# Optimization experiments

Measured on AMD Instinct MI355X. Metric: run time of the kernel, lower is better.

## Reference

```python
"""Hybrid bidirectional encoder trunk, DEPTH consecutive layers.

Each layer: sandwich RMSNorm -> ONE combined input projection whose columns are
partitioned among four parallel head groups (A: differential attention, B: multi-head
latent attention, C: GQA with qk-RMSNorm and 2-D axial rotary, D: LongNet dilated
sliding-window attention) -> head-group outputs concatenated -> ONE output projection
-> post RMSNorm -> residual add; then sandwich-normed dense SwiGLU FFN. A T5 relative
position bias table (32 buckets, one column per head of A and D) is shared by all layers.
All mixers are bidirectional.

Inputs: x (BATCH, SEQ, D_MODEL) float32; per-layer weights stacked on a leading DEPTH axis.
Output: (BATCH, SEQ, D_MODEL).
"""
import math
import jax
import jax.numpy as jnp
from jax import lax
import numpy as np

D_MODEL = 2048
BATCH = 1
SEQ = 16384
DEPTH = 4

HEAD_DIM = 128
HEADS_PER_MIXER = D_MODEL // HEAD_DIM // 4
D_MIX = 4 * HEADS_PER_MIXER * HEAD_DIM
Q_BLOCK = 128
GRID_W = 64
NORM_EPS = 1e-6
ROPE_THETA = 10000.0

A_HEADS = HEADS_PER_MIXER
A_HALF = HEAD_DIM // 2
B_HEADS = HEADS_PER_MIXER
B_Q_RANK = 512
B_KV_RANK = 256
B_NOPE = 128
B_ROPE = 64
B_V = HEAD_DIM
C_HEADS = HEADS_PER_MIXER
C_KV_HEADS = C_HEADS // 2
D_HEADS = HEADS_PER_MIXER
D_PATTERNS = ((128, 1), (512, 4), (2048, 16))
D_PAD = max(w // 2 for w, _ in D_PATTERNS)

REL_BUCKETS = 32
REL_MAX_DIST = 1024
REL_HEADS = A_HEADS + D_HEADS

FFN_HIDDEN = -(-(8 * D_MODEL) // (3 * 256)) * 256

A_W = A_HEADS * HEAD_DIM
C_QW = C_HEADS * HEAD_DIM
C_KVW = C_KV_HEADS * HEAD_DIM
D_W = D_HEADS * HEAD_DIM
IN_SIZES = (A_W, A_W, A_W, B_Q_RANK, B_KV_RANK, B_ROPE, C_QW, C_KVW, C_KVW, D_W, D_W, D_W)
IN_COLS = sum(IN_SIZES)
SPLIT_POINTS = tuple(sum(IN_SIZES[:i + 1]) for i in range(len(IN_SIZES) - 1))


def _rmsnorm(x, g):
    xf = x.astype(jnp.float32)
    y = xf * lax.rsqrt(jnp.mean(xf * xf, axis=-1, keepdims=True) + NORM_EPS)
    return (y * g.astype(jnp.float32)).astype(x.dtype)


def _rope_cos_sin(pos, dim):
    inv = ROPE_THETA ** (-jnp.arange(0, dim, 2, dtype=jnp.float32) / dim)
    ang = pos.astype(jnp.float32)[:, None] * inv[None, :]
    return jnp.cos(ang), jnp.sin(ang)


def _apply_rope(x, cos, sin):
    half = x.shape[-1] // 2
    x1 = x[..., :half].astype(jnp.float32)
    x2 = x[..., half:].astype(jnp.float32)
    c = cos[None, :, None, :]
    s = sin[None, :, None, :]
    return jnp.concatenate([x1 * c - x2 * s, x2 * c + x1 * s], axis=-1).astype(x.dtype)


def _axial_rope(x, cos_r, sin_r, cos_c, sin_c):
    half = x.shape[-1] // 2
    return jnp.concatenate([_apply_rope(x[..., :half], cos_r, sin_r),
                            _apply_rope(x[..., half:], cos_c, sin_c)], axis=-1)


def _t5_bucket(rel):
    half = REL_BUCKETS // 2
    max_exact = half // 2
    ret = jnp.where(rel > 0, half, 0)
    n = jnp.abs(rel)
    nf = jnp.maximum(n, max_exact).astype(jnp.float32)
    large = max_exact + (jnp.log(nf / max_exact) / math.log(REL_MAX_DIST / max_exact)
                         * (half - max_exact)).astype(jnp.int32)
    large = jnp.minimum(large, half - 1)
    return ret + jnp.where(n < max_exact, n, large)


def _blocked_attention(q, k, v):
    b, s, hq, dq = q.shape
    hk = k.shape[2]
    g = hq // hk
    nb = s // Q_BLOCK
    scale = dq ** -0.5
    qblocks = jnp.swapaxes(q.reshape(b, nb, Q_BLOCK, hk, g, dq), 0, 1)

    def block(qb):
        logits = jnp.einsum('bqhgd,bkhd->bhgqk', qb, k).astype(jnp.float32) * scale
        p = jax.nn.softmax(logits, axis=-1)
        return jnp.einsum('bhgqk,bkhd->bqhgd', p.astype(v.dtype), v)

    o = lax.map(block, qblocks)
    return jnp.swapaxes(o, 0, 1).reshape(b, s, hq, v.shape[-1])


def _diff_attention(q, k, v, lam, bias_table):
    b, s = q.shape[0], q.shape[1]
    nb = s // Q_BLOCK
    scale = A_HALF ** -0.5
    kpos = jnp.arange(s, dtype=jnp.int32)
    qblocks = jnp.swapaxes(q.reshape(b, nb, Q_BLOCK, A_HEADS, 2, A_HALF), 0, 1)
    starts = jnp.arange(nb, dtype=jnp.int32) * Q_BLOCK

    def block(args):
        qb, start = args
        qpos = start + jnp.arange(Q_BLOCK, dtype=jnp.int32)
        bias = bias_table[_t5_bucket(kpos[None, :] - qpos[:, None])].astype(jnp.float32)
        logits = jnp.einsum('bqhmd,bkhmd->bmhqk', qb, k).astype(jnp.float32) * scale
        logits = logits + jnp.transpose(bias, (2, 0, 1))[None, None]
        p = jax.nn.softmax(logits, axis=-1)
        w = p[:, 0] - lam * p[:, 1]
        return jnp.einsum('bhqk,bkhd->bqhd', w.astype(v.dtype), v)

    o = lax.map(block, (qblocks, starts))
    return jnp.swapaxes(o, 0, 1).reshape(b, s, A_HEADS, HEAD_DIM)


def _dilated_offsets():
    rows = []
    for w, r in D_PATTERNS:
        n = (w // 2) // r
        rows.append(np.arange(-n, n + 1, dtype=np.int32) * r)
    return jnp.asarray(np.stack(rows))


def _dilated_attention(q, k, v, bias_table):
    b, s, h, d = q.shape
    nb = s // Q_BLOCK
    scale = d ** -0.5
    offs = _dilated_offsets()
    bias = jnp.transpose(bias_table[_t5_bucket(offs)], (0, 2, 1)).astype(jnp.float32)
    pad = ((0, 0), (D_PAD, D_PAD), (0, 0), (0, 0))
    kp = jnp.pad(k, pad)
    vp = jnp.pad(v, pad)
    qblocks = jnp.swapaxes(q.reshape(b, nb, Q_BLOCK, h, d), 0, 1)
    starts = jnp.arange(nb, dtype=jnp.int32) * Q_BLOCK

    def block(args):
        qb, start = args
        qpos = start + jnp.arange(Q_BLOCK, dtype=jnp.int32)
        kpos = qpos[:, None, None] + offs[None]
        valid = (kpos >= 0) & (kpos < s)
        kg = kp[:, kpos + D_PAD]
        vg = vp[:, kpos + D_PAD]
        logits = jnp.einsum('bqhd,bqpjhd->bqphj', qb, kg).astype(jnp.float32) * scale + bias[None, None]
        logits = jnp.where(valid[None, :, :, None, :], logits, -jnp.inf)
        lse = jax.nn.logsumexp(logits, axis=-1)
        p = jnp.exp(logits - lse[..., None])
        o = jnp.einsum('bqphj,bqpjhd->bqphd', p.astype(v.dtype), vg)
        alpha = jax.nn.softmax(lse, axis=2)
        return jnp.einsum('bqph,bqphd->bqhd', alpha.astype(v.dtype), o)

    o = lax.map(block, (qblocks, starts))
    return jnp.swapaxes(o, 0, 1).reshape(b, s, h, d)


def setup_inputs(seed: int = 0) -> dict:
    key = jax.random.key(seed)
    ks = jax.random.split(key, 18)
    f32 = jnp.float32

    def nrm(k, shape, scale):
        return jax.random.normal(k, shape, f32) * scale

    def gain(k, shape):
        return 1.0 + 0.02 * jax.random.normal(k, shape, f32)

    return {
        'x': nrm(ks[0], (BATCH, SEQ, D_MODEL), 1.0),
        'rel_bias': nrm(ks[1], (REL_BUCKETS, REL_HEADS), 0.5),
        'norm_mix_pre': gain(ks[2], (DEPTH, D_MODEL)),
        'norm_mix_post': gain(ks[3], (DEPTH, D_MODEL)),
        'norm_ffn_pre': gain(ks[4], (DEPTH, D_MODEL)),
        'norm_ffn_post': gain(ks[5], (DEPTH, D_MODEL)),
        'w_in': nrm(ks[6], (DEPTH, D_MODEL, IN_COLS), D_MODEL ** -0.5),
        'diff_lambda': nrm(ks[7], (DEPTH, 4, A_HALF), 0.1),
        'diff_subln': gain(ks[8], (DEPTH, HEAD_DIM)),
        'mla_q_norm': gain(ks[9], (DEPTH, B_Q_RANK)),
        'mla_kv_norm': gain(ks[10], (DEPTH, B_KV_RANK)),
        'mla_w_uq': nrm(ks[11], (DEPTH, B_Q_RANK, B_HEADS * (B_NOPE + B_ROPE)), B_Q_RANK ** -0.5),
        'mla_w_ukv': nrm(ks[12], (DEPTH, B_KV_RANK, B_HEADS * (B_NOPE + B_V)), B_KV_RANK ** -0.5),
        'gqa_q_norm': gain(ks[13], (DEPTH, HEAD_DIM)),
        'gqa_k_norm': gain(ks[14], (DEPTH, HEAD_DIM)),
        'w_out': nrm(ks[15], (DEPTH, D_MIX, D_MODEL), D_MIX ** -0.5),
        'w_gate_up': nrm(ks[16], (DEPTH, D_MODEL, 2 * FFN_HIDDEN), D_MODEL ** -0.5),
        'w_down': nrm(ks[17], (DEPTH, FFN_HIDDEN, D_MODEL), FFN_HIDDEN ** -0.5),
    }


def reference(x, rel_bias, norm_mix_pre, norm_mix_post, norm_ffn_pre, norm_ffn_post, w_in,
              diff_lambda, diff_subln, mla_q_norm, mla_kv_norm, mla_w_uq, mla_w_ukv,
              gqa_q_norm, gqa_k_norm, w_out, w_gate_up, w_down):
    b, s, _ = x.shape
    rows = s // GRID_W
    pos = jnp.arange(s, dtype=jnp.int32)
    row_idx = jnp.repeat(jnp.arange(rows, dtype=jnp.int32), GRID_W)
    col_idx = pos % GRID_W
    cos_1d, sin_1d = _rope_cos_sin(pos, B_ROPE)
    cos_r, sin_r = _rope_cos_sin(row_idx, HEAD_DIM // 2)
    cos_c, sin_c = _rope_cos_sin(col_idx, HEAD_DIM // 2)
    bias_a = rel_bias[:, :A_HEADS]
    bias_d = rel_bias[:, A_HEADS:]

    for l in range(DEPTH):
        h = _rmsnorm(x, norm_mix_pre[l])
        (a_q, a_k, a_v, b_cq, b_ckv, b_kpe, c_q, c_k, c_v, d_q, d_k, d_v) = jnp.split(
            h @ w_in[l], SPLIT_POINTS, axis=-1)

        lam_init = 0.8 - 0.6 * math.exp(-0.3 * l)
        lv = diff_lambda[l].astype(jnp.float32)
        lam = jnp.exp(jnp.sum(lv[0] * lv[1])) - jnp.exp(jnp.sum(lv[2] * lv[3])) + lam_init
        o_a = _diff_attention(a_q.reshape(b, s, A_HEADS, 2, A_HALF),
                              a_k.reshape(b, s, A_HEADS, 2, A_HALF),
                              a_v.reshape(b, s, A_HEADS, HEAD_DIM), lam, bias_a)
        o_a = _rmsnorm(o_a, diff_subln[l]) * (1.0 - lam_init)

        q_b = (_rmsnorm(b_cq, mla_q_norm[l]) @ mla_w_uq[l]).reshape(b, s, B_HEADS, B_NOPE + B_ROPE)
        kv_b = (_rmsnorm(b_ckv, mla_kv_norm[l]) @ mla_w_ukv[l]).reshape(b, s, B_HEADS, B_NOPE + B_V)
        q_b = jnp.concatenate([q_b[..., :B_NOPE], _apply_rope(q_b[..., B_NOPE:], cos_1d, sin_1d)], axis=-1)
        k_pe = jnp.broadcast_to(_apply_rope(b_kpe[:, :, None, :], cos_1d, sin_1d), (b, s, B_HEADS, B_ROPE))
        k_b = jnp.concatenate([kv_b[..., :B_NOPE], k_pe], axis=-1)
        o_b = _blocked_attention(q_b, k_b, kv_b[..., B_NOPE:])

        q_c = _axial_rope(_rmsnorm(c_q.reshape(b, s, C_HEADS, HEAD_DIM), gqa_q_norm[l]), cos_r, sin_r, cos_c, sin_c)
        k_c = _axial_rope(_rmsnorm(c_k.reshape(b, s, C_KV_HEADS, HEAD_DIM), gqa_k_norm[l]), cos_r, sin_r, cos_c, sin_c)
        o_c = _blocked_attention(q_c, k_c, c_v.reshape(b, s, C_KV_HEADS, HEAD_DIM))

        o_d = _dilated_attention(d_q.reshape(b, s, D_HEADS, HEAD_DIM),
                                 d_k.reshape(b, s, D_HEADS, HEAD_DIM),
                                 d_v.reshape(b, s, D_HEADS, HEAD_DIM), bias_d)

        mix = jnp.concatenate([o_a, o_b, o_c, o_d], axis=2).reshape(b, s, D_MIX)
        x = x + _rmsnorm(mix @ w_out[l], norm_mix_post[l])

        h = _rmsnorm(x, norm_ffn_pre[l])
        gate, up = jnp.split(h @ w_gate_up[l], 2, axis=-1)
        x = x + _rmsnorm((jax.nn.silu(gate) * up) @ w_down[l], norm_ffn_post[l])
    return x
```

## Files before the change

### kernel.hip

```cpp
#include <hip/hip_runtime.h>
#include <hip/hip_cooperative_groups.h>
#include <cstdio>
#include <cstdint>
namespace cg = cooperative_groups;

#ifndef MK_MULTI
#define MK_MULTI 0
#endif
#ifndef MK_PHMASK
#define MK_PHMASK 0xFFFFF
#endif
#define PHON(k) constexpr (((MK_PHMASK) >> (k)) & 1)
#ifndef MK_DUP_GEMM
#define MK_DUP_GEMM 1
#endif
#ifndef MK_DUP_ATT
#define MK_DUP_ATT 1
#endif

typedef unsigned short bf16_t;
typedef short bf16x8 __attribute__((ext_vector_type(8)));
typedef short s16x4 __attribute__((ext_vector_type(4)));
typedef float f32x2 __attribute__((ext_vector_type(2)));
typedef float f32x4 __attribute__((ext_vector_type(4)));
typedef float f32x16 __attribute__((ext_vector_type(16)));
typedef unsigned u32x2 __attribute__((ext_vector_type(2)));
typedef unsigned u32x4 __attribute__((ext_vector_type(4)));
#define LAS __attribute__((address_space(3)))

constexpr int S = 16384, DM = 2048, DEPTH = 4, NPROJ = 4928, LDP = 5120, FF = 5632, NGU = 2 * FF;
constexpr float EPS = 1e-6f;
constexpr int C_AQ = 0, C_AK = 512, C_AV = 1024, C_BCQ = 1536, C_BCKV = 2048, C_BKPE = 2304, C_CQ = 2368, C_CK = 2880, C_CV = 3136, C_DQ = 3392, C_DK = 3904, C_DV = 4416;
constexpr int TOFF = 1408, TBLN = 2824;

constexpr size_t MiB = 1u << 20;
constexpr size_t WS_PAR = 0, WS_TBLA = 1 * MiB, WS_TBLD = 1 * MiB + 65536, WS_COS = 2 * MiB, WS_SIN = 4 * MiB;
constexpr size_t WS_W = 8 * MiB, LW = 96 * MiB;
constexpr size_t W_IN = 0, W_UQ = 20 * MiB, W_UKV = 21 * MiB, W_OUT = 22 * MiB, W_GU = 30 * MiB, W_D = 74 * MiB;
constexpr size_t WS_H = 392 * MiB, WS_PROJ = 456 * MiB, WS_CQN = 616 * MiB, WS_CKVN = 632 * MiB, WS_KPE = 640 * MiB, WS_QC = 642 * MiB, WS_KC = 658 * MiB;
constexpr size_t WS_QB = 666 * MiB, WS_KVB = 690 * MiB, WS_MIX = 722 * MiB, WS_Y = 786 * MiB, WS_HID = 914 * MiB, WS_TMP = 1090 * MiB, WS_END = 1122 * MiB;

constexpr int LDS_BYTES = 163840;

__device__ __forceinline__ float bf2f(unsigned short b) { return __uint_as_float(((unsigned)b) << 16); }
__device__ __forceinline__ unsigned f2bf(float f) { unsigned u = __float_as_uint(f); return (u + 0x7fffu + ((u >> 16) & 1u)) >> 16; }
__device__ __forceinline__ unsigned pk2(float lo, float hi) { return f2bf(lo) | (f2bf(hi) << 16); }
__device__ __forceinline__ unsigned cvt_pk_bf16(float lo, float hi) { unsigned r; asm volatile("v_cvt_pk_bf16_f32 %0, %1, %2" : "=v"(r) : "v"(lo), "v"(hi)); return r; }
__device__ __forceinline__ int lane_id_v() { int l; asm volatile("v_mbcnt_lo_u32_b32 %0, -1, 0\n\tv_mbcnt_hi_u32_b32 %0, -1, %0" : "=v"(l)); return l; }
template <int M> __device__ __forceinline__ float swz_xor(float v) { return __int_as_float(__builtin_amdgcn_ds_swizzle(__float_as_int(v), (M << 10) | 0x1f)); }
__device__ __forceinline__ float wave_sum(float v) {
    v += swz_xor<1>(v); v += swz_xor<2>(v); v += swz_xor<4>(v); v += swz_xor<8>(v); v += swz_xor<16>(v);
    auto rr = __builtin_amdgcn_permlane32_swap(__float_as_uint(v), __float_as_uint(v), false, false);
    return __uint_as_float(rr[0]) + __uint_as_float(rr[1]);
}

namespace pg8 {
constexpr int BM = 256, BK = 64, HALF = 128, HTB = HALF * BK * 2, STAGE_BYTES = 8 * HTB, NXCD = 8, WGM = 8;
__host__ __device__ __forceinline__ int lds_byte(int r, int c) { const int st = (r >> 4) * 2 + (c >> 5), rr = r & 15, cc = c & 31, ob = rr * 64 + cc * 2; return st * 1024 + (ob ^ (((ob >> 9) & 1) << 5)); }
__host__ __device__ __forceinline__ void stage_rc(int b, int& R, int& C) { const int st = b / 1024, sb = b % 1024, swz = sb ^ (((sb >> 9) & 1) << 5); R = (st >> 1) * 16 + swz / 64; C = (st & 1) * 32 + (swz % 64) / 2; }
__host__ __device__ __forceinline__ int perm32(int rho) { const int n = rho >> 4, i = rho & 15; return 8 * (i >> 2) + 4 * n + (i & 3); }

struct Unit { int pm, pn; };
struct Gemm { const bf16_t* A; const bf16_t* Bt; int M, N, K; };

// ... 207 lines not shown
#pragma unroll
  for (int r = 0; r < 16; ++r) p0[r] = __builtin_amdgcn_exp2f(p0[r]);
}
__device__ __forceinline__ void finishSM(f32x16& p0, f32x16& p1, float alpha, float& l_reg, bf16x8& pa0, bf16x8& pa1, bf16x8& pa2, bf16x8& pa3) {
#pragma unroll
  for (int r = 0; r < 16; ++r) p1[r] = __builtin_amdgcn_exp2f(p1[r]);
  float ps = 0;
#pragma unroll
  for (int r = 0; r < 16; ++r) ps += p0[r];
#pragma unroll
  for (int r = 0; r < 16; ++r) ps += p1[r];
  { auto rr = __builtin_amdgcn_permlane32_swap(__float_as_uint(ps), __float_as_uint(ps), false, false);
    ps = __uint_as_float(rr[0]) + __uint_as_float(rr[1]); }
  l_reg = l_reg * alpha + ps;
#define PK4(P, BASE, OUT) do { unsigned a0 = cvtpk(P[BASE + 0], P[BASE + 1]), a1 = cvtpk(P[BASE + 2], P[BASE + 3]);   \
    unsigned b0 = cvtpk(P[BASE + 4], P[BASE + 5]), b1 = cvtpk(P[BASE + 6], P[BASE + 7]);                              \
    auto r0 = __builtin_amdgcn_permlane32_swap(a0, b0, false, false); auto r1 = __builtin_amdgcn_permlane32_swap(a1, b1, false, false); \
    u32x4 w = {r0[0], r1[0], r0[1], r1[1]}; OUT = *reinterpret_cast<bf16x8*>(&w); } while (0)
  PK4(p0, 0, pa0); PK4(p0, 8, pa1); PK4(p1, 0, pa2); PK4(p1, 8, pa3);
#undef PK4
}
template <int NDQ, int NQL>
__device__ __forceinline__ void qkt(f32x16& p0, f32x16& p1, const f32x16& negm, const char* Ks, const bf16x8* qr, const char* qls, int r32, int hi) {
  constexpr int ROWB = NDQ * 32, NQR = NDQ - NQL;
#pragma unroll
  for (int d0 = 0; d0 < NDQ; ++d0) { const int cb = (d0 * 16 + hi * 8) * 2;
    bf16x8 b0 = *reinterpret_cast<const bf16x8*>(Ks + r32 * ROWB + (cb ^ ((r32 & 7) << 4)));
    bf16x8 b1 = *reinterpret_cast<const bf16x8*>(Ks + (32 + r32) * ROWB + (cb ^ ((r32 & 7) << 4)));
    bf16x8 q;
    if constexpr (NQL > 0) { if (d0 < NQR) q = qr[d0 < NQR ? d0 : 0]; else q = *reinterpret_cast<const bf16x8*>(qls + (d0 - NQR) * 1024); }
    else q = qr[d0];
    if (d0 == 0) { p0 = __builtin_amdgcn_mfma_f32_32x32x16_bf16(b0, q, negm, 0, 0, 0); p1 = __builtin_amdgcn_mfma_f32_32x32x16_bf16(b1, q, negm, 0, 0, 0); }
    else { p0 = __builtin_amdgcn_mfma_f32_32x32x16_bf16(b0, q, p0, 0, 0, 0); p1 = __builtin_amdgcn_mfma_f32_32x32x16_bf16(b1, q, p1, 0, 0, 0); } }
}
__device__ __forceinline__ int v_st(int k, int c) { const int kk = (k & ~0xC) | ((k & 4) << 1) | ((k & 8) >> 1); return ((kk >> 3) * 4 + (c >> 5)) * 512 + ((kk & 7) * 32 + (c & 31)) * 2; }
__device__ __forceinline__ int v_rd_base(int lane) { return ((lane & 3) << 3) | (((lane >> 2) & 3) << 6) | (((lane >> 4) & 1) << 5) | (((lane >> 5) & 1) << 8); }
constexpr int v_rd_off(int d0, int ks, int half) { return d0 * 512 + ks * 4096 + half * 2048; }
template <int OFF> __device__ __forceinline__ s16x4 tr_read(int vb) {
  s16x4 r; asm volatile("ds_read_b64_tr_b16 %0, %1 offset:%2" : "=&v"(r) : "v"(vb), "i"(OFF) : "memory"); return r;
}
template <int D0> __device__ __forceinline__ void pv_one(f32x16& od, int vb, bf16x8 pa0, bf16x8 pa1, bf16x8 pa2, bf16x8 pa3) {
  const s16x4 l0 = tr_read<v_rd_off(D0, 0, 0)>(vb), h0 = tr_read<v_rd_off(D0, 0, 1)>(vb), l1 = tr_read<v_rd_off(D0, 1, 0)>(vb), h1 = tr_read<v_rd_off(D0, 1, 1)>(vb);
  const s16x4 l2 = tr_read<v_rd_off(D0, 2, 0)>(vb), h2 = tr_read<v_rd_off(D0, 2, 1)>(vb), l3 = tr_read<v_rd_off(D0, 3, 0)>(vb), h3 = tr_read<v_rd_off(D0, 3, 1)>(vb);
  asm volatile("s_waitcnt lgkmcnt(0)" ::: "memory"); SBAR();
#define PK(L, H) (bf16x8){L[0], L[1], L[2], L[3], H[0], H[1], H[2], H[3]}
  od = __builtin_amdgcn_mfma_f32_32x32x16_bf16(pa0, PK(l0, h0), od, 0, 0, 0);
  od = __builtin_amdgcn_mfma_f32_32x32x16_bf16(pa1, PK(l1, h1), od, 0, 0, 0);
  od = __builtin_amdgcn_mfma_f32_32x32x16_bf16(pa2, PK(l2, h2), od, 0, 0, 0);
  od = __builtin_amdgcn_mfma_f32_32x32x16_bf16(pa3, PK(l3, h3), od, 0, 0, 0);
#undef PK
}
// ... 26 lines not shown
#pragma unroll
    for (int d0 = NDQ - NQL; d0 < 8; ++d0) *reinterpret_cast<bf16x8*>(qls + (d0 - (NDQ - NQL)) * 1024) = *reinterpret_cast<const bf16x8*>(Qw + d0 * 16);
    const int qrow = q0 + wid * QBLK + r32;
#pragma unroll
    for (int pr = 0; pr < 2; ++pr) {
      const bf16x8 xa = *reinterpret_cast<const bf16x8*>(Qw + (8 + pr) * 16), xb = *reinterpret_cast<const bf16x8*>(Qw + (10 + pr) * 16);
      const float* cp = cosp + (size_t)qrow * 32 + pr * 16 + hi * 8; const float* sp = sinp + (size_t)qrow * 32 + pr * 16 + hi * 8;
      const f32x4 c0 = *(const f32x4*)cp, c1 = *(const f32x4*)(cp + 4), s0 = *(const f32x4*)sp, s1 = *(const f32x4*)(sp + 4);
      float ya[8], yb[8];
#pragma unroll
      for (int t = 0; t < 8; ++t) { const float x1 = bf2f((unsigned short)xa[t]), x2 = bf2f((unsigned short)xb[t]); const float c = t < 4 ? c0[t & 3] : c1[t & 3], sn = t < 4 ? s0[t & 3] : s1[t & 3];
        ya[t] = x1 * c - x2 * sn; yb[t] = x2 * c + x1 * sn; }
      u32x4 wa = {pk2(ya[0], ya[1]), pk2(ya[2], ya[3]), pk2(ya[4], ya[5]), pk2(ya[6], ya[7])}, wb = {pk2(yb[0], yb[1]), pk2(yb[2], yb[3]), pk2(yb[4], yb[5]), pk2(yb[6], yb[7])};
      *reinterpret_cast<u32x4*>(qls + (8 + pr - (NDQ - NQL)) * 1024) = wa; *reinterpret_cast<u32x4*>(qls + (10 + pr - (NDQ - NQL)) * 1024) = wb; }
  } else {
#pragma unroll
  for (int d0 = NDQ - NQL; d0 < NDQ; ++d0) *reinterpret_cast<bf16x8*>(qls + (d0 - (NDQ - NQL)) * 1024) = *reinterpret_cast<const bf16x8*>(Qw + d0 * 16);
  }
  const int sr = tid >> 4, sc = (tid & 15) * 8, vst0 = v_st(sr, sc), vst1 = v_st(32 + sr, sc);
  const int sr8 = tid >> 3, sc8 = (tid & 7) * 8;
  const int vb0 = (int)(uintptr_t)V_lds + v_rd_base(lane);
  const int qlane = q0 + wid * QBLK + r32;
  struct { bf16x8 vs0, vs1, ks0, ks1, ks2; } sr_[SDEPTH];
#define KSWZ(row, colB) ((row) * ROWB + ((colB) ^ (((row) & 7) << 4)))
#define SLOAD(i, k0) do { sr_[i].vs0 = *reinterpret_cast<const bf16x8*>(&Vh[(long)((k0) + sr) * ldv + sc]); sr_[i].vs1 = *reinterpret_cast<const bf16x8*>(&Vh[(long)((k0) + 32 + sr) * ldv + sc]); \
    if constexpr (NDQ == 4) { sr_[i].ks0 = *reinterpret_cast<const bf16x8*>(&Kh[(long)((k0) + sr8) * ldk + sc8]); } \
    else { sr_[i].ks0 = *reinterpret_cast<const bf16x8*>(&Kh[(long)((k0) + sr) * ldk + sc]); sr_[i].ks1 = *reinterpret_cast<const bf16x8*>(&Kh[(long)((k0) + 32 + sr) * ldk + sc]); \
      if constexpr (NDQ == 12) { sr_[i].ks2 = *reinterpret_cast<const bf16x8*>(&K2[(long)((k0) + sr8) * ldk2 + sc8]); } } } while (0)
#define SWRITE(b, i) do { *(bf16x8*)(V_lds + (b) * SHM_V + vst0) = sr_[i].vs0; *(bf16x8*)(V_lds + (b) * SHM_V + vst1) = sr_[i].vs1; \
    if constexpr (NDQ == 4) { *(bf16x8*)(K_lds + (b) * SHM_K + KSWZ(sr8, sc8 * 2)) = sr_[i].ks0; } \
    else { *(bf16x8*)(K_lds + (b) * SHM_K + KSWZ(sr, sc * 2)) = sr_[i].ks0; *(bf16x8*)(K_lds + (b) * SHM_K + KSWZ(32 + sr, sc * 2)) = sr_[i].ks1; \
      if constexpr (NDQ == 12) { *(bf16x8*)(K_lds + (b) * SHM_K + KSWZ(sr8, 256 + sc8 * 2)) = sr_[i].ks2; } } } while (0)
#define SWAIT() do { if constexpr (SDEPTH == 2) { if constexpr (NDQ == 4) asm volatile("s_waitcnt vmcnt(3)" ::: "memory"); else if constexpr (NDQ == 8) asm volatile("s_waitcnt vmcnt(4)" ::: "memory"); else asm volatile("s_waitcnt vmcnt(5)" ::: "memory"); } \
    else asm volatile("s_waitcnt vmcnt(0)" ::: "memory"); } while (0)
#define RESC(a) do { if (__any((a) < 1.f)) { if (hi == 0) al_l[r32] = (a); asm volatile("s_waitcnt lgkmcnt(0)" ::: "memory"); \
    _Pragma("unroll") for (int d = 0; d < 4; ++d) _Pragma("unroll") for (int r = 0; r < 16; ++r) o[d][r] *= al_l[crow(r, hi)]; } } while (0)
#define BIASADD(P0, P1, kt0) do { if constexpr (BIAS) { const int dlo_ = (kt0) - q0 - 255, dhi_ = (kt0) + 63 - q0; \
    if (!(dlo_ >= 1024) && !(dhi_ <= -1024)) { const float* tb_ = tbl_l + ((kt0) - qlane + TOFF + 4 * hi); \
      _Pragma("unroll") for (int r = 0; r < 16; ++r) { P0[r] += tb_[(r & 3) + 8 * (r >> 2)]; P1[r] += tb_[32 + (r & 3) + 8 * (r >> 2)]; } } } } while (0)
#define NEGM_UPD(kt0) do { float nmj_ = -mC; if constexpr (BIAS) { const int dlo_ = (kt0) - q0 - 255, dhi_ = (kt0) + 63 - q0; if (dlo_ >= 1024) nmj_ += cb_hi; else if (dhi_ <= -1024) nmj_ += cb_lo; } \
    if (__any(nmj_ != nm_cur)) { nm_cur = nmj_; _Pragma("unroll") for (int r = 0; r < 16; ++r) negm[r] = nmj_; } } while (0)
  f32x16 pA0, pA1, pB0, pB1; float alA, alB; bf16x8 pa0, pa1, pa2, pa3; const int NT = nkeys / KVBLK;
  constexpr int SE = 0, SO = SDEPTH - 1;
  SLOAD(SE, kbeg); asm volatile("s_waitcnt vmcnt(0)" ::: "memory"); SWRITE(0, SE); __syncthreads();
  NEGM_UPD(kbeg); qkt<NDQ, NQL>(pA0, pA1, negm, K_lds, qr, qls, r32, hi); BIASADD(pA0, pA1, kbeg); partialSM<true>(pA0, pA1, mC, alA);
  SLOAD(SO, kbeg + KVBLK); if constexpr (SDEPTH == 2) { if (2 < NT) SLOAD(SE, kbeg + 2 * KVBLK); }
  SWAIT(); SWRITE(1, SO); __syncthreads();
// ... 41 lines not shown
#pragma unroll
    for (int r = 0; r < 16; ++r) { const int orow = crow(r, hi); float v[4]; float ss = 0.f;
#pragma unroll
      for (int d0 = 0; d0 < 4; ++d0) { v[d0] = Tw[orow * 128 + d0 * 32 + r32] - lam * (o[d0][r] * rli[r]); ss += v[d0] * v[d0]; }
      ss += swz_xor<1>(ss); ss += swz_xor<2>(ss); ss += swz_xor<4>(ss); ss += swz_xor<8>(ss); ss += swz_xor<16>(ss);
      const float rs = rsqrtf(ss * (1.0f / 128.0f) + EPS);
#pragma unroll
      for (int d0 = 0; d0 < 4; ++d0) Ow[(long)orow * ldo + d0 * 32 + r32] = (bf16_t)f2bf(v[d0] * rs * sg[d0]); }
  }
#undef KSWZ
#undef SLOAD
#undef SWRITE
#undef SWAIT
#undef RESC
#undef BIASADD
#undef NEGM_UPD
}

template <int M>
__device__ __forceinline__ void qkt_map(f32x16& p0, f32x16& p1, const char* Ks, const char* qls, int r32, int hi) {
  p0 = f32x16{}; p1 = f32x16{};
#pragma unroll
  for (int d0 = 0; d0 < 4; ++d0) { const int cb = (M * 64 + d0 * 16 + hi * 8) * 2;
    bf16x8 b0 = *reinterpret_cast<const bf16x8*>(Ks + r32 * 256 + (cb ^ ((r32 & 7) << 4)));
    bf16x8 b1 = *reinterpret_cast<const bf16x8*>(Ks + (32 + r32) * 256 + (cb ^ ((r32 & 7) << 4)));
    bf16x8 q = *reinterpret_cast<const bf16x8*>(qls + (M * 4 + d0) * 1024);
    p0 = __builtin_amdgcn_mfma_f32_32x32x16_bf16(b0, q, p0, 0, 0, 0);
    p1 = __builtin_amdgcn_mfma_f32_32x32x16_bf16(b1, q, p1, 0, 0, 0);
    if (d0 == 1) SBAR(); }
}
__device__ __forceinline__ void softmax_tile(f32x16& p0, f32x16& p1, float& m, float& l, float& alpha, float cb, bf16x8& pa0, bf16x8& pa1, bf16x8& pa2, bf16x8& pa3) {
  float pmax = p0[0];
#pragma unroll
  for (int r = 1; r < 16; ++r) pmax = fmaxf(pmax, p0[r]);
#pragma unroll
  for (int r = 0; r < 16; ++r) pmax = fmaxf(pmax, p1[r]);
  { auto rr = __builtin_amdgcn_permlane32_swap(__float_as_uint(pmax), __float_as_uint(pmax), false, false);
    pmax = fmaxf(__uint_as_float(rr[0]), __uint_as_float(rr[1])); }
  pmax += cb;
  float mn;
  if (__builtin_expect(__all(pmax - m <= THR2), 1)) { mn = m; alpha = 1.f; }
  else { mn = fmaxf(m, pmax); alpha = __builtin_amdgcn_exp2f(m - mn); m = mn; }
  const float off = cb - mn;
#pragma unroll
  for (int r = 0; r < 16; ++r) p0[r] = __builtin_amdgcn_exp2f(p0[r] + off);
#pragma unroll
  for (int r = 0; r < 16; ++r) p1[r] = __builtin_amdgcn_exp2f(p1[r] + off);
  float ps = 0;
// ... 26 lines not shown
  oa = __builtin_amdgcn_mfma_f32_32x32x16_bf16(pa3, v3, oa, 0, 0, 0);
  ob = __builtin_amdgcn_mfma_f32_32x32x16_bf16(pb3, v3, ob, 0, 0, 0);
#undef PK
}
__device__ __forceinline__ void attn_unit_A2(const bf16_t* __restrict__ Qb, int ldq, const bf16_t* __restrict__ Kh, int ldk, const bf16_t* __restrict__ Vh, int ldv, int nkeys, int q0,
                                             const float* __restrict__ tblg, float cb_lo, float cb_hi, bf16_t* __restrict__ Obf, int ldo, float lam, const float* __restrict__ subln, float post, char* lds, const int wave0) {
  constexpr int ROWB = 256, SHM_K = 64 * ROWB;
  int tid_ = wave0 * 64 + lane_id_v();
  const int tid = tid_, wid = tid >> 6, lane = tid & 63, r32 = lane & 31, hi = lane >> 5;
  char* V_lds = lds; char* K_lds = lds + LDS_K_OFF;
  float* ws = (float*)(lds + LDS_WS_OFF) + wid * 64; float* sl0 = ws; float* sl1 = ws + 32;
  float* tbl_l = (float*)(lds + LDS_TBL_OFF);
  char* qls = lds + LDS_Q_OFF + wid * 8192 + lane * 16;
  __syncthreads();
  for (int i = tid; i < TBLN; i += 512) tbl_l[i] = tblg[i];
  { const bf16_t* Qw = Qb + (long)(wid * QBLK + r32) * ldq + hi * 8;
#pragma unroll
    for (int i = 0; i < 8; ++i) *reinterpret_cast<bf16x8*>(qls + i * 1024) = *reinterpret_cast<const bf16x8*>(Qw + i * 16); }
  float m0 = -1e30f, m1 = -1e30f, l0 = 0.f, l1 = 0.f; f32x16 oa[4] = {}, ob[4] = {};
  const int sr = tid >> 4, sc = (tid & 15) * 8, vst0 = v_st(sr, sc), vst1 = v_st(32 + sr, sc);
  const int vb0 = (int)(uintptr_t)V_lds + v_rd_base(lane);
  const int qlane = q0 + wid * QBLK + r32;
  bf16x8 vs0, vs1, ks0, ks1;
#define KSWZ(row, colB) ((row) * ROWB + ((colB) ^ (((row) & 7) << 4)))
#define SLOAD2(k0) do { vs0 = *reinterpret_cast<const bf16x8*>(&Vh[(long)((k0) + sr) * ldv + sc]); vs1 = *reinterpret_cast<const bf16x8*>(&Vh[(long)((k0) + 32 + sr) * ldv + sc]); \
    ks0 = *reinterpret_cast<const bf16x8*>(&Kh[(long)((k0) + sr) * ldk + sc]); ks1 = *reinterpret_cast<const bf16x8*>(&Kh[(long)((k0) + 32 + sr) * ldk + sc]); } while (0)
#define SWRITE2(b) do { *(bf16x8*)(V_lds + (b) * SHM_V + vst0) = vs0; *(bf16x8*)(V_lds + (b) * SHM_V + vst1) = vs1; \
    *(bf16x8*)(K_lds + (b) * SHM_K + KSWZ(sr, sc * 2)) = ks0; *(bf16x8*)(K_lds + (b) * SHM_K + KSWZ(32 + sr, sc * 2)) = ks1; } while (0)
#define RESC2(O, SL, a) do { if (__any((a) < 1.f)) { if (hi == 0) SL[r32] = (a); asm volatile("s_waitcnt lgkmcnt(0)" ::: "memory"); \
    _Pragma("unroll") for (int d = 0; d < 4; ++d) _Pragma("unroll") for (int r = 0; r < 16; ++r) O[d][r] *= SL[crow(r, hi)]; } } while (0)
  const int NT = nkeys / KVBLK;
  SLOAD2(0); asm volatile("s_waitcnt vmcnt(0)" ::: "memory"); SWRITE2(0); __syncthreads();
  for (int j = 0; j < NT; ++j) {
    const int b = j & 1, kt0 = j * KVBLK;
    const int dlo_ = kt0 - q0 - 255, dhi_ = kt0 + 63 - q0;
    float cb = 0.f; const bool nearb = !(dlo_ >= 1024) && !(dhi_ <= -1024);
    if (dlo_ >= 1024) cb = cb_hi; else if (dhi_ <= -1024) cb = cb_lo;
    const float* tb_ = tbl_l + (kt0 - qlane + TOFF + 4 * hi);
    f32x16 s0, s1; bf16x8 pa0, pa1, pa2, pa3; float al0, al1;
    const int vb = vb0 + b * (int)SHM_V;
    qkt_map<0>(s0, s1, K_lds + b * SHM_K, qls, r32, hi);
    SBAR();
    if (nearb) {
#pragma unroll
      for (int r = 0; r < 8; ++r) { s0[r] += tb_[(r & 3) + 8 * (r >> 2)]; s1[r] += tb_[32 + (r & 3) + 8 * (r >> 2)]; }
      SBAR();
#pragma unroll
// ... 118 lines not shown
}

__device__ __forceinline__ void head_norm_axial(const bf16_t* __restrict__ src, bf16_t* __restrict__ dst, const float* __restrict__ g, const float* __restrict__ COS, const float* __restrict__ SIN, int row, int t, float oscale) {
    float v[8];
#pragma unroll
    for (int s = 0; s < 4; ++s) { const unsigned w = *(const unsigned*)(src + 32 * s + 2 * t); v[2 * s] = bf2f((unsigned short)(w & 0xffff)); v[2 * s + 1] = bf2f((unsigned short)(w >> 16)); }
    float ss = 0.f;
#pragma unroll
    for (int i = 0; i < 8; ++i) ss += v[i] * v[i];
    ss += swz_xor<1>(ss); ss += swz_xor<2>(ss); ss += swz_xor<4>(ss); ss += swz_xor<8>(ss);
    const float rs = rsqrtf(ss * (1.0f / 128.0f) + EPS);
#pragma unroll
    for (int s = 0; s < 4; ++s) { v[2 * s] *= rs * oscale * g[32 * s + 2 * t]; v[2 * s + 1] *= rs * oscale * g[32 * s + 2 * t + 1]; }
    const int pr = row >> 6, pc = row & 63;
    float o[8];
#pragma unroll
    for (int e = 0; e < 2; ++e) { const int i = 2 * t + e;
        { const float c = COS[pr * 32 + i], s = SIN[pr * 32 + i]; const float x1 = v[e], x2 = v[2 + e]; o[e] = x1 * c - x2 * s; o[2 + e] = x2 * c + x1 * s; }
        { const float c = COS[pc * 32 + i], s = SIN[pc * 32 + i]; const float x1 = v[4 + e], x2 = v[6 + e]; o[4 + e] = x1 * c - x2 * s; o[6 + e] = x2 * c + x1 * s; } }
#pragma unroll
    for (int s = 0; s < 4; ++s) *(unsigned*)(dst + 32 * s + 2 * t) = pk2(o[2 * s], o[2 * s + 1]);
}

struct Args { const float* in[18]; float* out; unsigned char* ws; int ph_lo, ph_hi; };

__global__ void __launch_bounds__(512, 2) mega_fwd(Args args) {
    extern __shared__ __attribute__((aligned(16))) unsigned char lds[];
    const int G = gridDim.x, bid = blockIdx.x, NGW = G * 8;
    const int wave0 = __builtin_amdgcn_readfirstlane((int)threadIdx.x >> 6);
    typedef const __attribute__((address_space(4))) Args* KArgP;
    LAS unsigned char* ldsl = (LAS unsigned char*)lds;
#define x_in (kap->in[0])
#define rel_bias (kap->in[1])
#define norm_mix_pre (kap->in[2])
#define norm_mix_post (kap->in[3])
#define norm_ffn_pre (kap->in[4])
#define norm_ffn_post (kap->in[5])
#define w_in (kap->in[6])
#define diff_lambda (kap->in[7])
#define diff_subln (kap->in[8])
#define mla_q_norm (kap->in[9])
#define mla_kv_norm (kap->in[10])
#define mla_w_uq (kap->in[11])
#define mla_w_ukv (kap->in[12])
#define gqa_q_norm (kap->in[13])
#define gqa_k_norm (kap->in[14])
#define w_out (kap->in[15])
#define w_gate_up (kap->in[16])
#define w_down (kap->in[17])
#define xres (kap->out)
#define ws (kap->ws)
#define PAR ((float*)(ws + WS_PAR))
#define TBLA ((float*)(ws + WS_TBLA))
#define TBLD ((float*)(ws + WS_TBLD))
#define COS ((float*)(ws + WS_COS))
#define SIN ((float*)(ws + WS_SIN))
#define H ((bf16_t*)(ws + WS_H))
#define PROJ ((bf16_t*)(ws + WS_PROJ))
#define CQN ((bf16_t*)(ws + WS_CQN))
#define CKVN ((bf16_t*)(ws + WS_CKVN))
#define KPE ((bf16_t*)(ws + WS_KPE))
#define QC ((bf16_t*)(ws + WS_QC))
#define KC ((bf16_t*)(ws + WS_KC))
#define QB ((bf16_t*)(ws + WS_QB))
#define KVB ((bf16_t*)(ws + WS_KVB))
#define MIX ((bf16_t*)(ws + WS_MIX))
#define Y ((bf16_t*)(ws + WS_Y))
#define HID ((bf16_t*)(ws + WS_HID))
#define TMP ((float*)(ws + WS_TMP))
#define wl (ws + WS_W + (size_t)l * LW)

    const int lo = args.ph_lo, hi_ph = args.ph_hi; int ph = 0;
#define PH_BEGIN if (ph >= lo && ph < hi_ph) { KArgP kap = (KArgP)__builtin_amdgcn_kernarg_segment_ptr(); asm volatile("" : "+s"(kap)); \
    int tid_ = wave0 * 64 + lane_id_v(); const int tid = tid_, lane = tid & 63, wave = __builtin_amdgcn_readfirstlane(tid >> 6), gw = bid * 8 + wave; (void)lane; (void)gw;
#define PH_END } if (ph >= lo && ph + 1 < hi_ph) { cg::this_grid().sync(); } ++ph;

    PH_BEGIN
    if PHON(0) {
        LAS float* scr = (LAS float*)(ldsl + wave * 16384);
        for (int l = 0; l < DEPTH; ++l) {
            transpose_matrix<2>(w_in + (size_t)l * DM * NPROJ, DM, NPROJ, (bf16_t*)(wl + W_IN), scr, lane, gw, NGW);
            transpose_matrix<3>(mla_w_uq + (size_t)l * 512 * 768, 512, 768, (bf16_t*)(wl + W_UQ), scr, lane, gw, NGW);
            transpose_matrix<0>(mla_w_ukv + (size_t)l * 256 * 1024, 256, 1024, (bf16_t*)(wl + W_UKV), scr, lane, gw, NGW);
            transpose_matrix<0>(w_out + (size_t)l * DM * DM, DM, DM, (bf16_t*)(wl + W_OUT), scr, lane, gw, NGW);
            transpose_matrix<1>(w_gate_up + (size_t)l * DM * NGU, DM, NGU, (bf16_t*)(wl + W_GU), scr, lane, gw, NGW);
            transpose_matrix<0>(w_down + (size_t)l * FF * DM, FF, DM, (bf16_t*)(wl + W_D), scr, lane, gw, NGW);
            { u32x4* z = (u32x4*)((bf16_t*)(wl + W_IN) + (size_t)NPROJ * DM); const int n16 = (LDP - NPROJ) * DM * 2 / 16;
              for (int i = bid * 512 + tid; i < n16; i += G * 512) z[i] = (u32x4){0u, 0u, 0u, 0u}; }
        }
        const int gt = bid * 512 + tid, NT_ = G * 512;
        for (int i = gt; i < 4 * TBLN; i += NT_) { const int h = i / TBLN, d = (i % TBLN) - TOFF; const int b = t5_bucket(d);
            TBLA[i] = rel_bias[b * 8 + h] * 1.4426950408889634f;
            const int n = d < 0 ? -d : d; int mult = (n <= 64 ? 1 : 0) + (((n & 3) == 0 && n <= 256) ? 1 : 0) + (((n & 15) == 0 && n <= 1024) ? 1 : 0);
            TBLD[i] = mult ? (rel_bias[b * 8 + 4 + h] + logf((float)mult)) * 1.4426950408889634f : -1e30f; }
        for (int i = gt; i < S * 32; i += NT_) { const int pos = i >> 5, f = i & 31;
            const float inv = (float)pow(10000.0, -(double)(2 * f) / 64.0); const float ang = (float)pos * inv;
            COS[i] = (float)cos((double)ang); SIN[i] = (float)sin((double)ang); }
        if (bid == 0 && tid < DEPTH) { const float* lv = diff_lambda + tid * 256; float s1 = 0.f, s2 = 0.f;
// ... 138 lines not shown
#undef QB
#undef KVB
#undef MIX
#undef Y
#undef HID
#undef TMP
#undef wl

constexpr int N_PHASES = 1 + DEPTH * 9;

extern "C" void kernel_launch(void* const* d_in, const int* in_sizes, int n_in, void* d_out, int out_size, void* d_ws, size_t ws_size, hipStream_t stream) {
    static int grid = 0;
    if (grid == 0) {
        if (n_in != 18 || in_sizes[0] != S * DM || out_size != S * DM || ws_size < WS_END) {
            fprintf(stderr, "kernel_launch: unexpected shapes (n_in %d, in0 %d, out %d, ws %zu < %zu)\n", n_in, n_in > 0 ? in_sizes[0] : -1, out_size, ws_size, (size_t)WS_END); grid = -1; return; }
        int dev = 0, cus = 0, per_cu = 0;
        if (hipGetDevice(&dev) != hipSuccess || hipDeviceGetAttribute(&cus, hipDeviceAttributeMultiprocessorCount, dev) != hipSuccess) { grid = -1; return; }
        if (hipFuncSetAttribute((const void*)mega_fwd, hipFuncAttributeMaxDynamicSharedMemorySize, LDS_BYTES) != hipSuccess) { fprintf(stderr, "kernel_launch: hipFuncSetAttribute failed\n"); grid = -1; return; }
        if (hipOccupancyMaxActiveBlocksPerMultiprocessor(&per_cu, (const void*)mega_fwd, 512, LDS_BYTES) != hipSuccess || per_cu < 1) { fprintf(stderr, "kernel_launch: occupancy query says %d\n", per_cu); per_cu = 1; }
        (void)hipGetLastError();
        grid = cus;
    }
    if (grid < 0) return;
    Args a{};
    for (int i = 0; i < 18; ++i) a.in[i] = (const float*)d_in[i];
    a.out = (float*)d_out; a.ws = (unsigned char*)d_ws;
#if MK_MULTI
    for (int p = 0; p < N_PHASES; ++p) { a.ph_lo = p; a.ph_hi = p + 1; hipLaunchKernelGGL(mega_fwd, dim3(grid), dim3(512), LDS_BYTES, stream, a); }
#else
    a.ph_lo = 0; a.ph_hi = N_PHASES;
    void* kargs[] = {&a};
    hipError_t e = hipLaunchCooperativeKernel((const void*)mega_fwd, dim3(grid), dim3(512), kargs, LDS_BYTES, stream);
    if (e != hipSuccess) fprintf(stderr, "kernel_launch: cooperative launch failed: %s (grid %d)\n", hipGetErrorString(e), grid);
#endif
}
```

Before: 16.11 ms.

## Replace cooperative grid sync with hierarchical per-XCD atomic barrier and widen K swizzle

Replaces cg::this_grid().sync() between phases (except the first) with a custom two-level barrier: blocks first arrive at a per-XCD counter, then one leader per XCD arrives at a top-level counter, with generation words and spin timeouts, and the counters are zeroed by a memset before each launch. This is meant to cut the cost of the 36 grid-wide barriers by reducing cross-die atomic contention. Separately, the LDS XOR swizzle for K tiles is widened from 3 to 4 row bits when the head dimension is 128, to reduce bank conflicts. The custom barrier adds risk from its memory ordering and timeout logic, and it relies on the XCC id register.

```diff
diff --git a/kernel.hip b/kernel.hip
--- a/kernel.hip
+++ b/kernel.hip
@@ -35,11 +35,13 @@
 
 constexpr size_t MiB = 1u << 20;
 constexpr size_t WS_PAR = 0, WS_TBLA = 1 * MiB, WS_TBLD = 1 * MiB + 65536, WS_COS = 2 * MiB, WS_SIN = 4 * MiB;
+constexpr size_t WS_BAR = 6 * MiB, WS_BAR_BYTES = 16384;
 constexpr size_t WS_W = 8 * MiB, LW = 96 * MiB;
 constexpr size_t W_IN = 0, W_UQ = 20 * MiB, W_UKV = 21 * MiB, W_OUT = 22 * MiB, W_GU = 30 * MiB, W_D = 74 * MiB;
 constexpr size_t WS_H = 392 * MiB, WS_PROJ = 456 * MiB, WS_CQN = 616 * MiB, WS_CKVN = 632 * MiB, WS_KPE = 640 * MiB, WS_QC = 642 * MiB, WS_KC = 658 * MiB;
 constexpr size_t WS_QB = 666 * MiB, WS_KVB = 690 * MiB, WS_MIX = 722 * MiB, WS_Y = 786 * MiB, WS_HID = 914 * MiB, WS_TMP = 1090 * MiB, WS_END = 1122 * MiB;
 
+constexpr int LDS_ST_OFF = 163840 - 16;
 constexpr int LDS_BYTES = 163840;
 
 __device__ __forceinline__ float bf2f(unsigned short b) { return __uint_as_float(((unsigned)b) << 16); }
@@ -293,11 +295,11 @@
 }
 template <int NDQ, int NQL>
 __device__ __forceinline__ void qkt(f32x16& p0, f32x16& p1, const f32x16& negm, const char* Ks, const bf16x8* qr, const char* qls, int r32, int hi) {
-  constexpr int ROWB = NDQ * 32, NQR = NDQ - NQL;
+  constexpr int ROWB = NDQ * 32, NQR = NDQ - NQL, SWM = (NDQ == 8) ? 15 : 7;
 #pragma unroll
   for (int d0 = 0; d0 < NDQ; ++d0) { const int cb = (d0 * 16 + hi * 8) * 2;
-    bf16x8 b0 = *reinterpret_cast<const bf16x8*>(Ks + r32 * ROWB + (cb ^ ((r32 & 7) << 4)));
-    bf16x8 b1 = *reinterpret_cast<const bf16x8*>(Ks + (32 + r32) * ROWB + (cb ^ ((r32 & 7) << 4)));
+    bf16x8 b0 = *reinterpret_cast<const bf16x8*>(Ks + r32 * ROWB + (cb ^ ((r32 & SWM) << 4)));
+    bf16x8 b1 = *reinterpret_cast<const bf16x8*>(Ks + (32 + r32) * ROWB + (cb ^ ((r32 & SWM) << 4)));
     bf16x8 q;
     if constexpr (NQL > 0) { if (d0 < NQR) q = qr[d0 < NQR ? d0 : 0]; else q = *reinterpret_cast<const bf16x8*>(qls + (d0 - NQR) * 1024); }
     else q = qr[d0];
@@ -370,7 +372,8 @@
   const int vb0 = (int)(uintptr_t)V_lds + v_rd_base(lane);
   const int qlane = q0 + wid * QBLK + r32;
   struct { bf16x8 vs0, vs1, ks0, ks1, ks2; } sr_[SDEPTH];
-#define KSWZ(row, colB) ((row) * ROWB + ((colB) ^ (((row) & 7) << 4)))
+  constexpr int SWM = (NDQ == 8) ? 15 : 7;
+#define KSWZ(row, colB) ((row) * ROWB + ((colB) ^ (((row) & SWM) << 4)))
 #define SLOAD(i, k0) do { sr_[i].vs0 = *reinterpret_cast<const bf16x8*>(&Vh[(long)((k0) + sr) * ldv + sc]); sr_[i].vs1 = *reinterpret_cast<const bf16x8*>(&Vh[(long)((k0) + 32 + sr) * ldv + sc]); \
     if constexpr (NDQ == 4) { sr_[i].ks0 = *reinterpret_cast<const bf16x8*>(&Kh[(long)((k0) + sr8) * ldk + sc8]); } \
     else { sr_[i].ks0 = *reinterpret_cast<const bf16x8*>(&Kh[(long)((k0) + sr) * ldk + sc]); sr_[i].ks1 = *reinterpret_cast<const bf16x8*>(&Kh[(long)((k0) + 32 + sr) * ldk + sc]); \
@@ -458,8 +461,8 @@
   p0 = f32x16{}; p1 = f32x16{};
 #pragma unroll
   for (int d0 = 0; d0 < 4; ++d0) { const int cb = (M * 64 + d0 * 16 + hi * 8) * 2;
-    bf16x8 b0 = *reinterpret_cast<const bf16x8*>(Ks + r32 * 256 + (cb ^ ((r32 & 7) << 4)));
-    bf16x8 b1 = *reinterpret_cast<const bf16x8*>(Ks + (32 + r32) * 256 + (cb ^ ((r32 & 7) << 4)));
+    bf16x8 b0 = *reinterpret_cast<const bf16x8*>(Ks + r32 * 256 + (cb ^ ((r32 & 15) << 4)));
+    bf16x8 b1 = *reinterpret_cast<const bf16x8*>(Ks + (32 + r32) * 256 + (cb ^ ((r32 & 15) << 4)));
     bf16x8 q = *reinterpret_cast<const bf16x8*>(qls + (M * 4 + d0) * 1024);
     p0 = __builtin_amdgcn_mfma_f32_32x32x16_bf16(b0, q, p0, 0, 0, 0);
     p1 = __builtin_amdgcn_mfma_f32_32x32x16_bf16(b1, q, p1, 0, 0, 0);
@@ -532,7 +535,7 @@
   const int vb0 = (int)(uintptr_t)V_lds + v_rd_base(lane);
   const int qlane = q0 + wid * QBLK + r32;
   bf16x8 vs0, vs1, ks0, ks1;
-#define KSWZ(row, colB) ((row) * ROWB + ((colB) ^ (((row) & 7) << 4)))
+#define KSWZ(row, colB) ((row) * ROWB + ((colB) ^ (((row) & 15) << 4)))
 #define SLOAD2(k0) do { vs0 = *reinterpret_cast<const bf16x8*>(&Vh[(long)((k0) + sr) * ldv + sc]); vs1 = *reinterpret_cast<const bf16x8*>(&Vh[(long)((k0) + 32 + sr) * ldv + sc]); \
     ks0 = *reinterpret_cast<const bf16x8*>(&Kh[(long)((k0) + sr) * ldk + sc]); ks1 = *reinterpret_cast<const bf16x8*>(&Kh[(long)((k0) + 32 + sr) * ldk + sc]); } while (0)
 #define SWRITE2(b) do { *(bf16x8*)(V_lds + (b) * SHM_V + vst0) = vs0; *(bf16x8*)(V_lds + (b) * SHM_V + vst1) = vs1; \
@@ -697,7 +700,63 @@
     for (int s = 0; s < 4; ++s) *(unsigned*)(dst + 32 * s + 2 * t) = pk2(o[2 * s], o[2 * s + 1]);
 }
 
-struct Args { const float* in[18]; float* out; unsigned char* ws; int ph_lo, ph_hi; };
+
+#define XB_TMO      128
+#define XB_XCNT(j)  (256  + 64 * (j))
+#define XB_XSUB(j)  (1280 + 64 * (j))
+#define XB_XGEN(j)  (2304 + 64 * (j))
+#define XB_TOP      3328
+#define XB_TOPGEN   3392
+#define XCD_BAR_WORDS 3456
+#define XB_SPIN_CAP (1u << 18)
+__device__ __forceinline__ unsigned xb_ld(unsigned* p)              { return __hip_atomic_load(p, __ATOMIC_RELAXED, __HIP_MEMORY_SCOPE_AGENT); }
+__device__ __forceinline__ unsigned xb_add(unsigned* p, unsigned v) { return __hip_atomic_fetch_add(p, v, __ATOMIC_RELAXED, __HIP_MEMORY_SCOPE_AGENT); }
+__device__ __forceinline__ unsigned xb_xcc_id() { return (unsigned)__builtin_amdgcn_s_getreg((3 << 11) | 20) & 0xFu; }
+#define XB_SPIN(cond, bar) do { unsigned _sp = 0; while (cond) { __builtin_amdgcn_s_sleep(1); \
+    if ((++_sp & 255u) == 0u) { if (xb_ld(&(bar)[XB_TMO])) break; if (_sp > XB_SPIN_CAP) { atomicAdd(&(bar)[XB_TMO], 1u); break; } } } } while (0)
+__device__ __forceinline__ void xcd_barrier_complete(unsigned* bar, unsigned x, unsigned& nloc, unsigned& nx) {
+    const unsigned G = gridDim.x * gridDim.y * gridDim.z;
+    unsigned sum, cnt, mine, sp = 0u;
+    for (;;) {
+        sum = 0u; cnt = 0u; mine = 0u;
+#pragma unroll
+        for (unsigned j = 0; j < 16; ++j) { const unsigned c = xb_ld(&bar[XB_XCNT(j)]); sum += c; cnt += (c > 0u) ? 1u : 0u; mine = (j == x) ? c : mine; }
+        if (sum == G) break;
+        __builtin_amdgcn_s_sleep(1);
+        if ((++sp & 255u) == 0u) { if (xb_ld(&bar[XB_TMO])) break; if (sp > XB_SPIN_CAP) { atomicAdd(&bar[XB_TMO], 1u); break; } }
+    }
+    nloc = mine > 0u ? mine : 1u; nx = cnt > 0u ? cnt : 1u;
+}
+__device__ __forceinline__ void xcd_barrier(unsigned* bar, volatile LAS unsigned* st, bool leader) {
+    asm volatile("s_waitcnt vmcnt(0)" ::: "memory");
+    __syncthreads();
+    if (leader) {
+        const unsigned x = xb_xcc_id();
+        __builtin_amdgcn_s_waitcnt(0);
+        unsigned nloc = st[0], nx = st[1];
+        if (nloc == 0u) { xcd_barrier_complete(bar, x, nloc, nx); st[0] = nloc; st[1] = nx; }
+        const unsigned old = xb_add(&bar[XB_XSUB(x)], 1u);
+        const unsigned gen = old / nloc;
+        if (old + 1u == (gen + 1u) * nloc) {
+            __builtin_amdgcn_fence(__ATOMIC_RELEASE, "agent");
+            asm volatile("s_waitcnt vmcnt(0)" ::: "memory");
+            const unsigned og = xb_add(&bar[XB_TOP], 1u);
+            const unsigned tg = og / nx;
+            if (og + 1u == (tg + 1u) * nx) xb_add(&bar[XB_TOPGEN], 1u);
+            else XB_SPIN(xb_ld(&bar[XB_TOPGEN]) == tg, bar);
+            __builtin_amdgcn_fence(__ATOMIC_ACQUIRE, "agent");
+            xb_add(&bar[XB_XGEN(x)], 1u);
+            asm volatile("s_waitcnt vmcnt(0)" ::: "memory");
+        } else {
+            XB_SPIN(xb_ld(&bar[XB_XGEN(x)]) == gen, bar);
+            __builtin_amdgcn_fence(__ATOMIC_ACQUIRE, "agent");
+            asm volatile("s_waitcnt vmcnt(0)" ::: "memory");
+        }
+    }
+    __syncthreads();
+}
+
+struct Args { const float* in[18]; float* out; unsigned char* wsp; int ph_lo, ph_hi; };
 
 __global__ void __launch_bounds__(512, 2) mega_fwd(Args args) {
     extern __shared__ __attribute__((aligned(16))) unsigned char lds[];
@@ -724,7 +783,7 @@
 #define w_gate_up (kap->in[16])
 #define w_down (kap->in[17])
 #define xres (kap->out)
-#define ws (kap->ws)
+#define ws (kap->wsp)
 #define PAR ((float*)(ws + WS_PAR))
 #define TBLA ((float*)(ws + WS_TBLA))
 #define TBLD ((float*)(ws + WS_TBLD))
@@ -745,10 +804,16 @@
 #define TMP ((float*)(ws + WS_TMP))
 #define wl (ws + WS_W + (size_t)l * LW)
 
+    volatile LAS unsigned* bst = (volatile LAS unsigned*)(ldsl + LDS_ST_OFF);
+    { const bool leader0 = (wave0 == 0) && (lane_id_v() == 0);
+      if (leader0) { bst[0] = 0u; bst[1] = 0u; }
+      __syncthreads();
+      if (leader0 && !MK_MULTI) { KArgP kap0 = (KArgP)__builtin_amdgcn_kernarg_segment_ptr(); (void)xb_add(&((unsigned*)(kap0->wsp + WS_BAR))[XB_XCNT(xb_xcc_id())], 1u); } }
     const int lo = args.ph_lo, hi_ph = args.ph_hi; int ph = 0;
 #define PH_BEGIN if (ph >= lo && ph < hi_ph) { KArgP kap = (KArgP)__builtin_amdgcn_kernarg_segment_ptr(); asm volatile("" : "+s"(kap)); \
     int tid_ = wave0 * 64 + lane_id_v(); const int tid = tid_, lane = tid & 63, wave = __builtin_amdgcn_readfirstlane(tid >> 6), gw = bid * 8 + wave; (void)lane; (void)gw;
-#define PH_END } if (ph >= lo && ph + 1 < hi_ph) { cg::this_grid().sync(); } ++ph;
+#define PH_END } if (ph >= lo && ph + 1 < hi_ph) { if (ph == 0) { cg::this_grid().sync(); } else { KArgP kapb = (KArgP)__builtin_amdgcn_kernarg_segment_ptr(); asm volatile("" : "+s"(kapb)); \
+      xcd_barrier((unsigned*)(kapb->wsp + WS_BAR), bst, (wave0 == 0) && (lane_id_v() == 0)); } } ++ph;
 
     PH_BEGIN
     if PHON(0) {
@@ -933,9 +998,10 @@
         grid = cus;
     }
     if (grid < 0) return;
+    if (hipMemsetAsync((char*)d_ws + WS_BAR, 0, WS_BAR_BYTES, stream) != hipSuccess) { fprintf(stderr, "kernel_launch: hipMemsetAsync of the barrier words failed\n"); return; }
     Args a{};
     for (int i = 0; i < 18; ++i) a.in[i] = (const float*)d_in[i];
-    a.out = (float*)d_out; a.ws = (unsigned char*)d_ws;
+    a.out = (float*)d_out; a.wsp = (unsigned char*)d_ws;
 #if MK_MULTI
     for (int p = 0; p < N_PHASES; ++p) { a.ph_lo = p; a.ph_hi = p + 1; hipLaunchKernelGGL(mega_fwd, dim3(grid), dim3(512), LDS_BYTES, stream, a); }
 #else
```

Measured after the change: 15.65 ms. 2.9% less time.
